# Kernel optimization log

Measured on AMD Instinct MI355X. Metric: run time of the kernel, lower is better.

The kernel has to match this reference:

```python
"""Two-layer hybrid bidirectional encoder trunk.

Layer 0 (even): RMSNorm -> one combined input projection partitioned among
  mixer A (short gated depthwise width-3 centred convolution, LFM2 style) and
  mixer B (chunked gMLP spatial gating unit, 128x128 position-mixing matrix per
  head group, full matrix since non-causal); each branch multiplied by its own
  SiLU gate path; branches concatenated -> one output projection -> residual.
Layer 1 (odd): RMSNorm -> one combined input projection partitioned among
  mixer C (RWKV-7 time mixing, forward and backward scans with separate
  token-shift / decay / in-context-rate parameters, summed) and mixer D
  (FNet-style real part of the 2-D DFT over (positions, group channels) followed
  by a per-group linear map); SiLU gates; concat -> output projection -> residual.
Final RMSNorm.

Input  x: (BATCH, SEQ, D_MODEL) float32
Output  : (BATCH, SEQ, D_MODEL)
"""
import jax, jax.numpy as jnp
from jax import lax

D_MODEL = 1024
BATCH = 2
SEQ = 8192
DEPTH = 2

N_EVEN = (DEPTH + 1) // 2
N_ODD = DEPTH // 2
RMS_EPS = 1e-6
A_WIDTH = D_MODEL
CONV_WIDTH = 3
B_WIDTH = D_MODEL
B_GROUPS = 8
CHUNK = 128
SGU_LN_EPS = 1e-5
C_WIDTH = D_MODEL
C_HEAD_DIM = 64
C_HEADS = C_WIDTH // C_HEAD_DIM
DECAY_LORA = 64
AAA_LORA = 64
GN_EPS = 64e-5
RWKV_STREAM = 3 * C_WIDTH + DECAY_LORA + AAA_LORA
RWKV_SPLITS = (C_WIDTH, 2 * C_WIDTH, 3 * C_WIDTH, 3 * C_WIDTH + DECAY_LORA)
D_WIDTH = D_MODEL // 2
D_GROUPS = 4
D_GROUP_DIM = D_WIDTH // D_GROUPS
EVEN_PROJ = 4 * A_WIDTH + 3 * B_WIDTH
EVEN_SPLITS = (A_WIDTH, 2 * A_WIDTH, 3 * A_WIDTH, 4 * A_WIDTH,
               4 * A_WIDTH + B_WIDTH, 4 * A_WIDTH + 2 * B_WIDTH)
ODD_PROJ = RWKV_STREAM + C_WIDTH + 2 * D_WIDTH
ODD_SPLITS = (RWKV_STREAM, RWKV_STREAM + C_WIDTH, RWKV_STREAM + C_WIDTH + D_WIDTH)


def rms_norm(x, g):
    xf = x.astype(jnp.float32)
    y = xf * lax.rsqrt(jnp.mean(xf * xf, axis=-1, keepdims=True) + RMS_EPS)
    return (y * g.astype(jnp.float32)).astype(x.dtype)


def layer_norm(x, g, b, eps):
    xf = x.astype(jnp.float32)
    mu = jnp.mean(xf, axis=-1, keepdims=True)
    var = jnp.mean(jnp.square(xf - mu), axis=-1, keepdims=True)
    y = (xf - mu) * lax.rsqrt(var + eps)
    return (y * g + b).astype(x.dtype)


def shift_prev(p):
    pad = [(0, 0)] * (p.ndim - 2) + [(1, 0), (0, 0)]
    return jnp.pad(p, pad)[..., :-1, :]


def shift_next(p):
    pad = [(0, 0)] * (p.ndim - 2) + [(0, 1), (0, 0)]
    return jnp.pad(p, pad)[..., 1:, :]


def short_conv_branch(h, gate_b, gate_c, conv_w):
    xc = gate_c * h
    y = conv_w[0] * shift_prev(xc) + conv_w[1] * xc + conv_w[2] * shift_next(xc)
    return gate_b * y


def chunked_sgu_branch(u, v, ln_g, ln_b, w_s, b_s):
    bsz, s, c = v.shape
    vn = layer_norm(v, ln_g, ln_b, SGU_LN_EPS)
    vc = vn.reshape(bsz, s // CHUNK, CHUNK, B_GROUPS, c // B_GROUPS)
    mixed = jnp.einsum('gij,bnjgd->bnigd', w_s, vc) + b_s.T[:, :, None]
    return u * mixed.reshape(bsz, s, c)


def wkv7_step(state, inp):
    r, w, k, v, a, b = inp
    sa = jnp.einsum('...ij,...j->...i', state, a)
    state = (state * w[..., None, :] + sa[..., :, None] * b[..., None, :]
             + v[..., :, None] * k[..., None, :])
    y = jnp.einsum('...ij,...j->...i', state, r)
    return state, y


def rwkv7_bidir_branch(p, mu, w0, w2, a0, a2, k_k, k_a, r_k, lnx_g, lnx_b):
    dtype = p.dtype
    bsz, s, _ = p.shape
    pf = p.astype(jnp.float32)
    shifted = jnp.stack([shift_prev(pf), shift_next(pf)])
    q = pf[None] + mu[:, None, None, :] * (shifted - pf[None])
    r, k, v, wd, ad = jnp.split(q, RWKV_SPLITS, axis=-1)
    z_w = w0[:, None, None, :] + jnp.einsum('dbsl,dlc->dbsc', jnp.tanh(wd), w2)
    decay = jnp.exp(-jnp.exp(-jax.nn.softplus(-z_w) - 0.5))
    a = jax.nn.sigmoid(a0[:, None, None, :] + jnp.einsum('dbsl,dlc->dbsc', ad, a2))
    heads = lambda t: t.reshape(t.shape[:3] + (C_HEADS, C_HEAD_DIM))
    kk = heads(k * k_k)
    kk = kk * lax.rsqrt(jnp.maximum(jnp.sum(kk * kk, axis=-1, keepdims=True), 1e-12))
    k = k * (1.0 + (a - 1.0) * k_a)
    r, k, v, decay, a = heads(r), heads(k), heads(v), heads(decay), heads(a)

    def to_scan(t):
        t = jnp.stack([t[0], jnp.flip(t[1], axis=1)])
        return jnp.moveaxis(t, 2, 0)

    init = jnp.zeros((2, bsz, C_HEADS, C_HEAD_DIM, C_HEAD_DIM), jnp.float32)
    xs = (to_scan(r), to_scan(decay), to_scan(k), to_scan(v), to_scan(-kk), to_scan(kk * a))
    _, y = lax.scan(wkv7_step, init, xs)
    y = jnp.moveaxis(y, 0, 2)
    y_sum = y[0] + jnp.flip(y[1], axis=1)
    out = layer_norm(y_sum, lnx_g.reshape(C_HEADS, C_HEAD_DIM),
                     lnx_b.reshape(C_HEADS, C_HEAD_DIM), GN_EPS)
    bonus = jnp.sum(r * k * r_k, axis=-1, keepdims=True) * v
    out = out + bonus[0] + bonus[1]
    return out.reshape(bsz, s, C_WIDTH).astype(dtype)


def fourier_branch(f, w_f):
    bsz, s, c = f.shape
    fg = f.reshape(bsz, s, D_GROUPS, D_GROUP_DIM).astype(jnp.float32)
    spec = jnp.fft.fft2(fg, axes=(1, 3), norm="ortho").real.astype(f.dtype)
    y = jnp.einsum('bsgd,gde->bsge', spec, w_f)
    return y.reshape(bsz, s, c)


def even_layer(h, w_in, conv_w, sgu_ln_g, sgu_ln_b, sgu_w, sgu_b, w_out):
    p = jnp.einsum('bsd,de->bse', h, w_in)
    xa, ba, ca, za, ub, vb, zb = jnp.split(p, EVEN_SPLITS, axis=-1)
    ya = short_conv_branch(xa, ba, ca, conv_w) * jax.nn.silu(za)
    yb = chunked_sgu_branch(ub, vb, sgu_ln_g, sgu_ln_b, sgu_w, sgu_b) * jax.nn.silu(zb)
    return jnp.einsum('bse,ed->bsd', jnp.concatenate([ya, yb], axis=-1), w_out)


def odd_layer(h, w_in, mu, w0, w2, a0, a2, k_k, k_a, r_k, lnx_g, lnx_b, fnet_w, w_out):
    p = jnp.einsum('bsd,de->bse', h, w_in)
    pc, zc, fd, zd = jnp.split(p, ODD_SPLITS, axis=-1)
    yc = rwkv7_bidir_branch(pc, mu, w0, w2, a0, a2, k_k, k_a, r_k, lnx_g, lnx_b) * jax.nn.silu(zc)
    yd = fourier_branch(fd, fnet_w) * jax.nn.silu(zd)
    return jnp.einsum('bse,ed->bsd', jnp.concatenate([yc, yd], axis=-1), w_out)


def setup_inputs(seed: int = 0) -> dict:
    key = jax.random.key(seed)
    ks = iter(jax.random.split(key, 32))
    nrm = lambda shape, scale: scale * jax.random.normal(next(ks), shape, jnp.float32)
    NE, NO = N_EVEN, N_ODD
    return {
        "x": nrm((BATCH, SEQ, D_MODEL), 1.0),
        "e_norm_g": 1.0 + nrm((NE, D_MODEL), 0.02),
        "e_w_in": nrm((NE, D_MODEL, EVEN_PROJ), D_MODEL ** -0.5),
        "e_conv_w": nrm((NE, CONV_WIDTH, A_WIDTH), CONV_WIDTH ** -0.5),
        "e_sgu_ln_g": 1.0 + nrm((NE, B_WIDTH), 0.02),
        "e_sgu_ln_b": nrm((NE, B_WIDTH), 0.02),
        "e_sgu_w": nrm((NE, B_GROUPS, CHUNK, CHUNK), CHUNK ** -0.5),
        "e_sgu_b": 1.0 + nrm((NE, B_GROUPS, CHUNK), 0.01),
        "e_w_out": nrm((NE, A_WIDTH + B_WIDTH, D_MODEL), (A_WIDTH + B_WIDTH) ** -0.5),
        "o_norm_g": 1.0 + nrm((NO, D_MODEL), 0.02),
        "o_w_in": nrm((NO, D_MODEL, ODD_PROJ), D_MODEL ** -0.5),
        "o_mu": jax.random.uniform(next(ks), (NO, 2, RWKV_STREAM), jnp.float32),
        "o_w0": nrm((NO, 2, C_WIDTH), 0.5),
        "o_w2": nrm((NO, 2, DECAY_LORA, C_WIDTH), 0.5 * DECAY_LORA ** -0.5),
        "o_a0": nrm((NO, 2, C_WIDTH), 0.1),
        "o_a2": nrm((NO, 2, AAA_LORA, C_WIDTH), 0.5 * AAA_LORA ** -0.5),
        "o_k_k": 0.85 + nrm((NO, C_WIDTH), 0.05),
        "o_k_a": 1.0 + nrm((NO, C_WIDTH), 0.05),
        "o_r_k": nrm((NO, C_HEADS, C_HEAD_DIM), 0.1),
        "o_lnx_g": 1.0 + nrm((NO, C_WIDTH), 0.02),
        "o_lnx_b": nrm((NO, C_WIDTH), 0.02),
        "o_fnet_w": nrm((NO, D_GROUPS, D_GROUP_DIM, D_GROUP_DIM), D_GROUP_DIM ** -0.5),
        "o_w_out": nrm((NO, C_WIDTH + D_WIDTH, D_MODEL), (C_WIDTH + D_WIDTH) ** -0.5),
        "final_norm_g": 1.0 + nrm((D_MODEL,), 0.02),
    }


def reference(x, e_norm_g, e_w_in, e_conv_w, e_sgu_ln_g, e_sgu_ln_b, e_sgu_w, e_sgu_b, e_w_out,
              o_norm_g, o_w_in, o_mu, o_w0, o_w2, o_a0, o_a2, o_k_k, o_k_a, o_r_k,
              o_lnx_g, o_lnx_b, o_fnet_w, o_w_out, final_norm_g):
    h = x
    for layer in range(DEPTH):
        i = layer // 2
        if layer % 2 == 0:
            h = h + even_layer(rms_norm(h, e_norm_g[i]), e_w_in[i], e_conv_w[i],
                               e_sgu_ln_g[i], e_sgu_ln_b[i], e_sgu_w[i], e_sgu_b[i], e_w_out[i])
        else:
            h = h + odd_layer(rms_norm(h, o_norm_g[i]), o_w_in[i], o_mu[i], o_w0[i], o_w2[i],
                              o_a0[i], o_a2[i], o_k_k[i], o_k_a[i], o_r_k[i],
                              o_lnx_g[i], o_lnx_b[i], o_fnet_w[i], o_w_out[i])
    return rms_norm(h, final_norm_g)
```

## Files before the change

kernel.hip:

```cpp
#include <hip/hip_runtime.h>
#include <hip/hip_cooperative_groups.h>
#include <cstdio>
#include <cstdint>
namespace cg = cooperative_groups;

#ifndef N_LAUNCH_MODE
#define N_LAUNCH_MODE 1
#endif

#ifndef REPMASK
#define REPMASK 0
#endif
#define LAS __attribute__((address_space(3)))
typedef _Float16 h16;
typedef _Float16 h16x8 __attribute__((ext_vector_type(8)));
typedef _Float16 h16x4 __attribute__((ext_vector_type(4)));
typedef float f32x2 __attribute__((ext_vector_type(2)));
typedef float f32x4 __attribute__((ext_vector_type(4)));
typedef float f32x16 __attribute__((ext_vector_type(16)));

constexpr int NTOK = 16384, DM = 1024, SEQ = 8192;
constexpr int LDS_MAIN = 131072;
constexpr int LDS_BYTES = LDS_MAIN + 16;
constexpr int NPHASE = 13;
constexpr size_t MiB = 1024 * 1024;
constexpr size_t WS_W1T = 0;
constexpr size_t WS_W2T = WS_W1T + (size_t)7168 * 1024 * 2;
constexpr size_t WS_W3T = WS_W2T + (size_t)1024 * 2048 * 2;
constexpr size_t WS_W4T = WS_W3T + (size_t)5376 * 1024 * 2;
constexpr size_t WS_STATS = 32 * MiB;
constexpr size_t WS_WSH = WS_STATS + 131072;
constexpr size_t WS_CWT = WS_WSH + 262144;
constexpr size_t WS_SBON = WS_CWT + 262144;
constexpr size_t WS_BAR = 35 * MiB;
constexpr size_t WS_XC = 36 * MiB, WS_G = 68 * MiB, WS_U = 100 * MiB, WS_V = 132 * MiB, WS_YCAT = 164 * MiB;
constexpr size_t WS_SPR = 0, WS_SPI = 232 * MiB;
constexpr size_t WS_O1 = 36 * MiB, WS_PC = 68 * MiB, WS_ZCD = 168 * MiB, WS_FD = 216 * MiB;

namespace pg8 {
constexpr int BM = 256, BK = 64, HALF = 128, HTB = HALF * BK * 2, STAGE_BYTES = 8 * HTB, NXCD = 8, WGM = 8;
__host__ __device__ __forceinline__ int lds_byte(int r, int c) { const int st = (r >> 4) * 2 + (c >> 5), rr = r & 15, cc = c & 31, ob = rr * 64 + cc * 2; return st * 1024 + (ob ^ (((ob >> 9) & 1) << 5)); }
__host__ __device__ __forceinline__ void stage_rc(int b, int& R, int& C) { const int st = b / 1024, sb = b % 1024, swz = sb ^ (((sb >> 9) & 1) << 5); R = (st >> 1) * 16 + swz / 64; C = (st & 1) * 32 + (swz % 64) / 2; }
struct Unit { int pm, pn; };
struct Gemm { const h16* A; const h16* Bt; int M, N, K; };
struct StaticOrder {
    int nM, nN, nwg, G, c;
    __host__ __device__ void init(int M, int N, int G_, int c_) { nM = M / BM; nN = N / BM; nwg = nM * nN; G = G_; c = c_; }
    __host__ __device__ bool next(int i, Unit& u) const {
        const long L = (long)i * G + c; if (L >= nwg) return false;
        int wgid = (int)L; { const int q = nwg / NXCD, r = nwg % NXCD, xcd = wgid % NXCD, off = wgid / NXCD; wgid = (xcd < r ? xcd * (q + 1) : r * (q + 1) + (xcd - r) * q) + off; }
        const int nig = WGM * nN, gid = wgid / nig, fm = gid * WGM, gsz = (nM - fm) < WGM ? (nM - fm) : WGM;
        u.pm = fm + ((wgid % nig) % gsz); u.pn = (wgid % nig) / gsz; return true;
    }
};
template <class Epi>
__device__ __forceinline__ void gemm_phase(LAS unsigned char* lds, const Gemm g, const StaticOrder& S, const Epi& E) {
    const int tid = threadIdx.x, wid = __builtin_amdgcn_readfirstlane(tid >> 6), lane = tid & 63, wr = wid >> 2, wc = wid & 3, fr = lane & 15, fq = lane >> 4;
    const int K = g.K, nt = K / BK;
    unsigned voffA[2], voffB[2];
// ... 204 lines not shown
    for (int j = 0; j < 4; ++j) { const f32x4 gg = *(const f32x4*)(g + 4 * lane + 256 * j); h16x4 o;
        o[0] = (h16)(v[j][0] * rs * gg[0]); o[1] = (h16)(v[j][1] * rs * gg[1]); o[2] = (h16)(v[j][2] * rs * gg[2]); o[3] = (h16)(v[j][3] * rs * gg[3]);
        *(h16x4*)(orow + 4 * lane + 256 * j) = o; }
}

__device__ __forceinline__ void phase0(const Params& p, LAS unsigned char* lds) {
    const int tid = threadIdx.x, lane = tid & 63, wave = tid >> 6;
    const int gw = blockIdx.x * 8 + wave, NGW = gridDim.x * 8;
    LAS float* scr = (LAS float*)(lds + wave * 8448);
    h16* W1T = (h16*)(p.ws + WS_W1T); h16* W2T = (h16*)(p.ws + WS_W2T); h16* W3T = (h16*)(p.ws + WS_W3T); h16* W4T = (h16*)(p.ws + WS_W4T);
    constexpr int I1 = 16 * 224, I2 = 32 * 32, I3 = 16 * 168, I4 = 24 * 32;
    for (int it = gw; it < I1 + I2 + I3 + I4; it += NGW) {
        int r = it;
        if (r < I1) { tr_item<1>(p.in[2], 1024, 7168, W1T, scr, r, 224, lane); continue; } r -= I1;
        if (r < I2) { tr_item<0>(p.in[8], 2048, 1024, W2T, scr, r, 32, lane); continue; } r -= I2;
        if (r < I3) { tr_item<2>(p.in[10], 1024, 5248, W3T, scr, r, 168, lane); continue; } r -= I3;
        tr_item<0>(p.in[22], 1536, 1024, W4T, scr, r, 32, lane);
    }
    h16* H0 = (h16*)p.out;
    for (int r = gw; r < NTOK; r += NGW) rms_row_f16(p.in[0] + (size_t)r * DM, nullptr, p.in[1], H0 + (size_t)r * DM, lane);
    const int gt = blockIdx.x * 512 + tid, NGT = gridDim.x * 512;
    h16* WSH = (h16*)(p.ws + WS_WSH);
    for (int i = gt; i < 8 * 128 * 128; i += NGT) WSH[i] = (h16)p.in[6][i];
    h16* CWT = (h16*)(p.ws + WS_CWT);
    const float* wf = p.in[21];
    for (int i = gt; i < 4 * 128 * 256; i += NGT) {
        const int k = i & 255, e = (i >> 8) & 127, g = i >> 15, d = k & 127; const bool sn = k >= 128;
        float s = 0.f;
        for (int dp = 0; dp < 128; ++dp) { const float fr = (float)((d * dp) & 127) * (1.f / 128.f);
            const float tw = sn ? __builtin_amdgcn_sinf(fr) : __builtin_amdgcn_cosf(fr);
            s += tw * wf[(g * 128 + dp) * 128 + e]; }
        CWT[i] = (h16)(s * 0.08838834764831845f);
    }
}

struct Epi1 {
    h16 *XC, *G, *U, *V;
    __device__ __forceinline__ void operator()(const f32x4 (&acc)[2][2][4][2], const pg8::Unit& u, int wr, int wc, int fr, int fq) const {
        const int T = u.pn; const int row0 = u.pm * 256 + wr * 64 + fr;
        if (T < 16) {
            const int ch = 64 * T + 16 * wc + 4 * fq;
#pragma unroll
            for (int ai = 0; ai < 2; ++ai)
#pragma unroll
                for (int m = 0; m < 4; ++m) { const size_t r = (size_t)(row0 + ai * 128 + m * 16);
                    const f32x4 xa = acc[ai][0][m][0], ba = acc[ai][0][m][1], ca = acc[ai][1][m][0], za = acc[ai][1][m][1];
                    h16x4 xc, gg;
#pragma unroll
                    for (int e = 0; e < 4; ++e) { xc[e] = (h16)(ca[e] * xa[e]); gg[e] = (h16)(ba[e] * silu_f(za[e])); }
                    *(h16x4*)(XC + r * 1024 + ch) = xc; *(h16x4*)(G + r * 1024 + ch) = gg; }
        } else if (T < 24) {
#pragma unroll
            for (int ai = 0; ai < 2; ++ai)
#pragma unroll
                for (int m = 0; m < 4; ++m) { const size_t r = (size_t)(row0 + ai * 128 + m * 16);
#pragma unroll
                    for (int n = 0; n < 2; ++n) { const int ch = 128 * (T - 16) + 32 * wc + 16 * n + 4 * fq;
                        const f32x4 ub = acc[ai][0][m][n], zb = acc[ai][1][m][n]; h16x4 o;
#pragma unroll
                        for (int e = 0; e < 4; ++e) o[e] = (h16)(ub[e] * silu_f(zb[e]));
                        *(h16x4*)(U + r * 1024 + ch) = o; } }
        } else {
#pragma unroll
            for (int ai = 0; ai < 2; ++ai)
#pragma unroll
                for (int m = 0; m < 4; ++m) { const size_t r = (size_t)(row0 + ai * 128 + m * 16);
#pragma unroll
                    for (int bj = 0; bj < 2; ++bj)
#pragma unroll
                        for (int n = 0; n < 2; ++n) { const int ch = 256 * (T - 24) + 128 * bj + 32 * wc + 16 * n + 4 * fq;
                            const f32x4 v = acc[ai][bj][m][n]; h16x4 o;
#pragma unroll
                            for (int e = 0; e < 4; ++e) o[e] = (h16)v[e];
                            *(h16x4*)(V + r * 1024 + ch) = o; } }
        }
    }
};
struct Epi2 {
    h16* O1;
    __device__ __forceinline__ void operator()(const f32x4 (&acc)[2][2][4][2], const pg8::Unit& u, int wr, int wc, int fr, int fq) const {
        const int row0 = u.pm * 256 + wr * 64 + fr, col0 = u.pn * 256 + wc * 32 + 4 * fq;
#pragma unroll
        for (int ai = 0; ai < 2; ++ai)
#pragma unroll
            for (int m = 0; m < 4; ++m) { const size_t r = (size_t)(row0 + ai * 128 + m * 16);
#pragma unroll
                for (int bj = 0; bj < 2; ++bj)
#pragma unroll
                    for (int n = 0; n < 2; ++n) { const f32x4 v = acc[ai][bj][m][n]; h16x4 o;
#pragma unroll
                        for (int e = 0; e < 4; ++e) o[e] = (h16)v[e];
                        *(h16x4*)(O1 + r * 1024 + col0 + bj * 128 + n * 16) = o; } }
    }
};
struct Epi3 {
    h16 *PC, *ZCD, *FD;
    __device__ __forceinline__ void operator()(const f32x4 (&acc)[2][2][4][2], const pg8::Unit& u, int wr, int wc, int fr, int fq) const {
        const int row0 = u.pm * 256 + wr * 64 + fr, col0 = u.pn * 256 + wc * 32 + 4 * fq;
#pragma unroll
        for (int bj = 0; bj < 2; ++bj)
#pragma unroll
            for (int n = 0; n < 2; ++n) { const int c = col0 + bj * 128 + n * 16;
                h16* base; size_t ld;
                if (c < 3200) { base = PC + c; ld = 3200; }
                else if (c < 4224) { base = ZCD + (c - 3200); ld = 1536; }
                else if (c < 4736) { base = FD + (c - 4224); ld = 512; }
                else if (c < 5248) { base = ZCD + 1024 + (c - 4736); ld = 1536; }
                else continue;
#pragma unroll
                for (int ai = 0; ai < 2; ++ai)
#pragma unroll
                    for (int m = 0; m < 4; ++m) { const size_t r = (size_t)(row0 + ai * 128 + m * 16); const f32x4 v = acc[ai][bj][m][n]; h16x4 o;
#pragma unroll
                        for (int e = 0; e < 4; ++e) o[e] = (h16)v[e];
                        *(h16x4*)(base + r * ld) = o; } }
    }
};
struct Epi4 {
    const float* X; const h16* O1; float* OUT;
    __device__ __forceinline__ void operator()(const f32x4 (&acc)[2][2][4][2], const pg8::Unit& u, int wr, int wc, int fr, int fq) const {
        const int row0 = u.pm * 256 + wr * 64 + fr, col0 = u.pn * 256 + wc * 32 + 4 * fq;
#pragma unroll
        for (int ai = 0; ai < 2; ++ai)
#pragma unroll
            for (int m = 0; m < 4; ++m) { const size_t r = (size_t)(row0 + ai * 128 + m * 16);
#pragma unroll
                for (int bj = 0; bj < 2; ++bj)
#pragma unroll
                    for (int n = 0; n < 2; ++n) { const size_t o = r * 1024 + col0 + bj * 128 + n * 16;
                        const f32x4 xv = *(const f32x4*)(X + o); const h16x4 ov = *(const h16x4*)(O1 + o); f32x4 v = acc[ai][bj][m][n];
                        v[0] += xv[0] + (float)ov[0]; v[1] += xv[1] + (float)ov[1]; v[2] += xv[2] + (float)ov[2]; v[3] += xv[3] + (float)ov[3];
                        *(f32x4*)(OUT + o) = v; } }
    }
};

__device__ __forceinline__ void phase_stats(const Params& p) {
    const int tid = threadIdx.x, lane = tid & 63, wave = tid >> 6;
    const int gw = blockIdx.x * 8 + wave, NGW = gridDim.x * 8;
    const h16* V = (const h16*)(p.ws + WS_V); float* ST = (float*)(p.ws + WS_STATS);
    for (int r = gw; r < NTOK; r += NGW) {
        const h16x8 a = *(const h16x8*)(V + (size_t)r * 1024 + 8 * lane), b = *(const h16x8*)(V + (size_t)r * 1024 + 512 + 8 * lane);
        float s = 0.f;
#pragma unroll
        for (int e = 0; e < 8; ++e) s += (float)a[e] + (float)b[e];
        const float mu = wave_sum(s) * (1.f / 1024.f); float q = 0.f;
#pragma unroll
        for (int e = 0; e < 8; ++e) { const float x = (float)a[e] - mu, y = (float)b[e] - mu; q += x * x + y * y; }
        const float rs = rsqrtf(wave_sum(q) * (1.f / 1024.f) + 1e-5f);
        if (lane == 0) { ST[2 * r] = mu; ST[2 * r + 1] = rs; }
    }
}

__device__ __forceinline__ void phase_mix0(const Params& p, LAS unsigned char* lds) {
    const int tid = threadIdx.x, lane = tid & 63, wave = tid >> 6;
    const h16* XC = (const h16*)(p.ws + WS_XC); const h16* G = (const h16*)(p.ws + WS_G); const h16* U = (const h16*)(p.ws + WS_U); const h16* V = (const h16*)(p.ws + WS_V);
// ... 1 lines not shown
    const float* cw = p.in[3];
    const int gt = blockIdx.x * 512 + tid, NGT = gridDim.x * 512;
    for (int idx = gt; idx < NTOK * 128; idx += NGT) {
        const int t = idx >> 7, c8 = (idx & 127) * 8, tp = t & (SEQ - 1);
        const h16x8 zero = {0, 0, 0, 0, 0, 0, 0, 0};
        const h16x8 x0 = *(const h16x8*)(XC + (size_t)t * 1024 + c8);
        const h16x8 xm = tp > 0 ? *(const h16x8*)(XC + (size_t)(t - 1) * 1024 + c8) : zero;
        const h16x8 xp = tp < SEQ - 1 ? *(const h16x8*)(XC + (size_t)(t + 1) * 1024 + c8) : zero;
        const h16x8 gg = *(const h16x8*)(G + (size_t)t * 1024 + c8);
        h16x8 o;
#pragma unroll
        for (int e = 0; e < 8; ++e) { const float y = cw[c8 + e] * (float)xm[e] + cw[1024 + c8 + e] * (float)x0[e] + cw[2048 + c8 + e] * (float)xp[e]; o[e] = (h16)(y * (float)gg[e]); }
        *(h16x8*)(YC + (size_t)t * 2048 + c8) = o;
    }
    const float* ST = (const float*)(p.ws + WS_STATS); const h16* WSH = (const h16*)(p.ws + WS_WSH);
    const float* lng = p.in[4]; const float* lnb = p.in[5]; const float* bs = p.in[7];
    LAS h16* vnT = (LAS h16*)lds;
    for (int it = blockIdx.x; it < 1024; it += gridDim.x) {
        const int g = it & 7, bn = it >> 3, t0 = bn * 128;
        __syncthreads();
#pragma unroll
        for (int q = 0; q < 4; ++q) { const int pc = tid + 512 * q, j = pc >> 4, d8 = (pc & 15) * 8;
            const h16x8 v = *(const h16x8*)(V + (size_t)(t0 + j) * 1024 + g * 128 + d8);
            const float mu = ST[2 * (t0 + j)], rs = ST[2 * (t0 + j) + 1];
#pragma unroll
            for (int e = 0; e < 8; ++e) vnT[(d8 + e) * 136 + j] = (h16)(((float)v[e] - mu) * rs * lng[g * 128 + d8 + e] + lnb[g * 128 + d8 + e]); }
        __syncthreads();
        const int itile = wave >> 1, dt0 = (wave & 1) * 2;
        f32x16 acc0, acc1;
#pragma unroll
        for (int e = 0; e < 16; ++e) { acc0[e] = 0.f; acc1[e] = 0.f; }
        const h16* Arow = WSH + ((size_t)g * 128 + itile * 32 + (lane & 31)) * 128 + 8 * (lane >> 5);
        const LAS h16* B0p = vnT + (dt0 * 32 + (lane & 31)) * 136 + 8 * (lane >> 5);
        const LAS h16* B1p = B0p + 32 * 136;
#pragma unroll
        for (int ks = 0; ks < 8; ++ks) {
            const h16x8 a = *(const h16x8*)(Arow + 16 * ks);
            const h16x8 b0 = *(const LAS h16x8*)(B0p + 16 * ks), b1 = *(const LAS h16x8*)(B1p + 16 * ks);
            acc0 = __builtin_amdgcn_mfma_f32_32x32x16_f16(a, b0, acc0, 0, 0, 0);
            acc1 = __builtin_amdgcn_mfma_f32_32x32x16_f16(a, b1, acc1, 0, 0, 0);
        }
#pragma unroll
        for (int r = 0; r < 16; ++r) { const int i = itile * 32 + (r & 3) + 8 * (r >> 2) + 4 * (lane >> 5); const size_t t = (size_t)(t0 + i);
            const float bias = bs[g * 128 + i];
            const int d0 = g * 128 + dt0 * 32 + (lane & 31);
            YC[t * 2048 + 1024 + d0] = (h16)((acc0[r] + bias) * (float)U[t * 1024 + d0]);
            YC[t * 2048 + 1024 + d0 + 32] = (h16)((acc1[r] + bias) * (float)U[t * 1024 + d0 + 32]); }
// ... 70 lines not shown

#define LDS_BAR() do { asm volatile("s_waitcnt lgkmcnt(0)" ::: "memory"); __builtin_amdgcn_s_barrier(); asm volatile("" ::: "memory"); } while (0)
#define LDS_WAIT() asm volatile("s_waitcnt lgkmcnt(0)" ::: "memory")
__device__ __forceinline__ void phase_scan(const Params& p, LAS unsigned char* lds) {
    const int tid = threadIdx.x, lane = tid & 63, wave = tid >> 6;
    const h16* PC = (const h16*)(p.ws + WS_PC);
    LAS h16* w2T = (LAS h16*)lds;
    LAS h16* a2T = w2T + 64 * 72;
    LAS unsigned char* priv = lds + 18432 + (wave & 3) * 4096;
    constexpr int SET_F = 5 * 2048 + 512;
    LAS float* OPS = (LAS float*)(lds + 18432 + 16384);
    LAS float* sYb = OPS + 2 * SET_F;
    for (int item = blockIdx.x; item < 256; item += gridDim.x) {
        const int xcd = item & 7, slot = item >> 3, gidx = xcd * 8 + (slot >> 2), q = slot & 3;
        const int dir = gidx >> 5, b = (gidx >> 4) & 1, h = gidx & 15;
        h16* Yd = (h16*)((unsigned char*)p.out + (size_t)dir * 32 * MiB);
        float* SB = (float*)(p.ws + WS_SBON) + (size_t)dir * NTOK * 16;
        const float* mu = p.in[11] + dir * 3200; const float* w0 = p.in[12] + dir * 1024 + 64 * h; const float* w2 = p.in[13] + (size_t)dir * 65536 + 64 * h;
        const float* a0 = p.in[14] + dir * 1024 + 64 * h; const float* a2 = p.in[15] + (size_t)dir * 65536 + 64 * h;
        const float* kkw = p.in[16] + 64 * h; const float* kaw = p.in[17] + 64 * h; const float* rkw = p.in[18] + 64 * h;
        __syncthreads();
        for (int i = tid; i < 4096; i += 512) { const int l = i >> 6, c = i & 63; w2T[c * 72 + l] = (h16)w2[l * 1024 + c]; a2T[c * 72 + l] = (h16)a2[l * 1024 + c]; }
        const int pw_ = wave & 3, s_sub = lane >> 3, c8 = (lane & 7) * 8, s_l = 8 * pw_ + s_sub;
        h16x8 mu_r8, mu_k8, mu_v8, mu_w8, mu_a8; float w0r[8], a0r[8], kkr[8], kar[8], rkr[8];
#pragma unroll
        for (int e = 0; e < 8; ++e) { mu_r8[e] = (h16)mu[64 * h + c8 + e]; mu_k8[e] = (h16)mu[1024 + 64 * h + c8 + e]; mu_v8[e] = (h16)mu[2048 + 64 * h + c8 + e]; mu_w8[e] = (h16)mu[3072 + c8 + e]; mu_a8[e] = (h16)mu[3136 + c8 + e];
            w0r[e] = w0[c8 + e]; a0r[e] = a0[c8 + e]; kkr[e] = kkw[c8 + e]; kar[e] = kaw[c8 + e]; rkr[e] = rkw[c8 + e]; }
        f32x2 S01 = {0.f, 0.f}, S23 = {0.f, 0.f};
        const int srow = 4 * (wave & 3) + (lane >> 4), j0 = 4 * (lane & 15);
        const h16x8 z8 = {0, 0, 0, 0, 0, 0, 0, 0};
        h16x8 pr, pk, pv, pw, pa, qr_, qk_, qv_, qw_, qa_;
#define SCAN_LOAD(chn) do { const int sg_ = (chn) * 32 + s_l; const int t_ = dir ? (SEQ - 1 - sg_) : sg_; \
            const size_t rowc_ = (size_t)(b * SEQ + t_) * 3200; const size_t rowp_ = (size_t)(b * SEQ + (dir ? t_ + 1 : t_ - 1)) * 3200; const bool hp_ = sg_ > 0; \
            pr = *(const h16x8*)(PC + rowc_ + 64 * h + c8); pk = *(const h16x8*)(PC + rowc_ + 1024 + 64 * h + c8); pv = *(const h16x8*)(PC + rowc_ + 2048 + 64 * h + c8); \
            pw = *(const h16x8*)(PC + rowc_ + 3072 + c8); pa = *(const h16x8*)(PC + rowc_ + 3136 + c8); \
            qr_ = hp_ ? *(const h16x8*)(PC + rowp_ + 64 * h + c8) : z8; qk_ = hp_ ? *(const h16x8*)(PC + rowp_ + 1024 + 64 * h + c8) : z8; qv_ = hp_ ? *(const h16x8*)(PC + rowp_ + 2048 + 64 * h + c8) : z8; \
            qw_ = hp_ ? *(const h16x8*)(PC + rowp_ + 3072 + c8) : z8; qa_ = hp_ ? *(const h16x8*)(PC + rowp_ + 3136 + c8) : z8; } while (0)
#define SCAN_YSTORE(chn) do { const int sg_ = (chn) * 32 + s_l; const int t_ = dir ? (SEQ - 1 - sg_) : sg_; \
            const f32x2 y2_ = *(const LAS f32x2*)(sYb + ((chn) & 1) * 512 + s_l * 16 + 2 * (lane & 7)); \
            typedef _Float16 h16x2_ __attribute__((ext_vector_type(2))); h16x2_ o_; o_[0] = (h16)y2_[0]; o_[1] = (h16)y2_[1]; \
            *(h16x2_*)(Yd + (size_t)(b * SEQ + t_) * 1024 + 64 * h + 16 * q + 2 * (lane & 7)) = o_; } while (0)
        if (wave >= 4) SCAN_LOAD(0);
        __syncthreads();
        for (int n = -1; n < SEQ / 32; ++n) {
            if (wave < 4) {
                if (n >= 0) {
                    __builtin_amdgcn_s_setprio(3);
                    const LAS float* sR = OPS + (n & 1) * SET_F + j0; const LAS float* sW = sR + 2048; const LAS float* sK = sW + 2048; const LAS float* sA = sK + 2048; const LAS float* sB = sA + 2048; const LAS float* sV = OPS + (n & 1) * SET_F + 10240;
                    LAS float* sY = sYb + (n & 1) * 512;
                    f32x4 a_ = *(const LAS f32x4*)(sA), w_ = *(const LAS f32x4*)(sW), b_ = *(const LAS f32x4*)(sB);
// ... 21 lines not shown
                            sa += dpp_f<0xB1>(sa); y += dpp_f<0xB1>(y);
                            sa += dpp_f<0x4E>(sa); y += dpp_f<0x4E>(y);
                            sa += dpp_f<0x141>(sa); y += dpp_f<0x141>(y);
                            sa += dpp_f<0x140>(sa); y += dpp_f<0x140>(y);
                            sY[((s - 1) & 31) * 16 + srow] = y;
                            const f32x2 sv = {sa, sa};
                            S01 = S01 * (f32x2){w_[0], w_[1]} + vv * (f32x2){k_[0], k_[1]};
                            S23 = S23 * (f32x2){w_[2], w_[3]} + vv * (f32x2){k_[2], k_[3]};
                            S01 = sv * (f32x2){b_[0], b_[1]} + S01;
                            S23 = sv * (f32x2){b_[2], b_[3]} + S23;
                            rp = r_;
                            a_ = a_n; w_ = w_n; b_ = b_n; k_ = k_n; r_ = r_n;
                        }
#pragma unroll
                        for (int u = 0; u < 4; ++u) vq[u] = vn[u];
                    }
                    { f32x2 yy = S01 * (f32x2){rp[0], rp[1]}; yy = S23 * (f32x2){rp[2], rp[3]} + yy; sY[31 * 16 + srow] = red16(yy[0] + yy[1]); }
                    __builtin_amdgcn_s_setprio(0);
                }
            } else {
                if (n + 1 < SEQ / 32) {
                    const int cn = n + 1;
                    const int sg = cn * 32 + s_l; const int t = dir ? (SEQ - 1 - sg) : sg;
                    float qr[8], qk[8], qv[8];
                    LAS h16* TWp = (LAS h16*)priv; LAS h16* QAp = TWp + 8 * 72;
                    { const h16x8 r8 = pr + mu_r8 * (qr_ - pr), k8 = pk + mu_k8 * (qk_ - pk), v8 = pv + mu_v8 * (qv_ - pv);
                      const h16x8 w8 = pw + mu_w8 * (qw_ - pw), a8 = pa + mu_a8 * (qa_ - pa);
                      h16x8 tw8;
#pragma unroll
                      for (int e = 0; e < 8; ++e) { qr[e] = (float)r8[e]; qk[e] = (float)k8[e]; qv[e] = (float)v8[e]; tw8[e] = (h16)tanh_f((float)w8[e]); }
                      *(LAS h16x8*)(TWp + s_sub * 72 + c8) = tw8; *(LAS h16x8*)(QAp + s_sub * 72 + c8) = a8; }
                    if (cn + 1 < SEQ / 32) SCAN_LOAD(cn + 1);
                    LDS_WAIT();
                    f32x4 accw[4], acca[4];
#pragma unroll
                    for (int ct = 0; ct < 4; ++ct) { accw[ct] = (f32x4){0.f, 0.f, 0.f, 0.f}; acca[ct] = (f32x4){0.f, 0.f, 0.f, 0.f}; }
#pragma unroll
                    for (int ks = 0; ks < 2; ++ks) {
                        const h16x8 atw = *(const LAS h16x8*)(TWp + (lane & 7) * 72 + 32 * ks + 8 * (lane >> 4));
                        const h16x8 aqa = *(const LAS h16x8*)(QAp + (lane & 7) * 72 + 32 * ks + 8 * (lane >> 4));
#pragma unroll
                        for (int ct = 0; ct < 4; ++ct) {
                            const h16x8 bw = *(const LAS h16x8*)(w2T + (16 * ct + (lane & 15)) * 72 + 32 * ks + 8 * (lane >> 4));
                            const h16x8 ba = *(const LAS h16x8*)(a2T + (16 * ct + (lane & 15)) * 72 + 32 * ks + 8 * (lane >> 4));
                            accw[ct] = __builtin_amdgcn_mfma_f32_16x16x32_f16(atw, bw, accw[ct], 0, 0, 0);
                            acca[ct] = __builtin_amdgcn_mfma_f32_16x16x32_f16(aqa, ba, acca[ct], 0, 0, 0);
                        }
                    }
                    LDS_WAIT();
                    { LAS float* Zd = (LAS float*)priv + (lane >> 5) * 512 + (4 * ((lane >> 4) & 1)) * 64 + (lane & 15);
#pragma unroll
                      for (int ct = 0; ct < 4; ++ct)
#pragma unroll
                          for (int r = 0; r < 4; ++r) Zd[r * 64 + 16 * ct] = (lane < 32) ? accw[ct][r] : acca[ct][r]; }
                    LDS_WAIT();
                    const LAS float* Zw = (const LAS float*)priv + s_sub * 64 + c8; const LAS float* Za = Zw + 512;
                    const f32x4 zw0 = *(const LAS f32x4*)Zw, zw1 = *(const LAS f32x4*)(Zw + 4), za0 = *(const LAS f32x4*)Za, za1 = *(const LAS f32x4*)(Za + 4);
                    LDS_WAIT();
                    float kk[8], av_[8], kn = 0.f, sbn = 0.f, kp[8], dec[8];
#pragma unroll
                    for (int e = 0; e < 8; ++e) { const float zw = (e < 4 ? zw0[e & 3] : zw1[e & 3]) + w0r[e], za = (e < 4 ? za0[e & 3] : za1[e & 3]) + a0r[e];
                        dec[e] = __expf(-0.6065306597126334f * sigmoid_f(zw)); av_[e] = sigmoid_f(za);
                        kk[e] = qk[e] * kkr[e]; kn += kk[e] * kk[e]; kp[e] = qk[e] * (1.f + (av_[e] - 1.f) * kar[e]); sbn += qr[e] * kp[e] * rkr[e]; }
                    kn = red8(kn); sbn = red8(sbn);
                    const float inv = rsqrtf(fmaxf(kn, 1e-12f));
                    LAS float* dR = OPS + (cn & 1) * SET_F + s_l * 64 + c8;
#pragma unroll
                    for (int hf = 0; hf < 2; ++hf) { f32x4 oR, oW, oK, oA, oB;
#pragma unroll
                        for (int e = 0; e < 4; ++e) { const int g = 4 * hf + e; const float kn_ = kk[g] * inv; oR[e] = qr[g]; oW[e] = dec[g]; oK[e] = kp[g]; oA[e] = -kn_; oB[e] = kn_ * av_[g]; }
                        *(LAS f32x4*)(dR + 4 * hf) = oR; *(LAS f32x4*)(dR + 2048 + 4 * hf) = oW; *(LAS f32x4*)(dR + 4096 + 4 * hf) = oK; *(LAS f32x4*)(dR + 6144 + 4 * hf) = oA; *(LAS f32x4*)(dR + 8192 + 4 * hf) = oB; }
                    if ((c8 >> 4) == q) { LAS float* dV = OPS + (cn & 1) * SET_F + 10240 + (c8 & 15) * 32 + s_l;
#pragma unroll
                        for (int e = 0; e < 8; ++e) dV[e * 32] = qv[e]; }
                    if (q == 0 && (lane & 7) == 0) SB[(size_t)(b * SEQ + t) * 16 + h] = sbn;
                }
                if (n >= 1) SCAN_YSTORE(n - 1);
            }
            LDS_BAR();
        }
        if (wave >= 4) SCAN_YSTORE(SEQ / 32 - 1);
#undef SCAN_LOAD
#undef SCAN_YSTORE
    }
}

__device__ __forceinline__ void phase_post(const Params& p) {
    const int tid = threadIdx.x;
    const h16* Y0 = (const h16*)p.out; const h16* Y1 = (const h16*)((const unsigned char*)p.out + 32 * MiB);
    const h16* PC = (const h16*)(p.ws + WS_PC); h16* ZCD = (h16*)(p.ws + WS_ZCD);
    const float* SB0 = (const float*)(p.ws + WS_SBON); const float* SB1 = SB0 + (size_t)NTOK * 16;
    const float* mu0 = p.in[11] + 2048; const float* mu1 = p.in[11] + 3200 + 2048;
    const float* lg = p.in[19]; const float* lb = p.in[20];
    const int gt = blockIdx.x * 512 + tid, NGT = gridDim.x * 512;
// ... 6 lines not shown
        const float mean = red16(s) * (1.f / 64.f); float q = 0.f;
#pragma unroll
        for (int e = 0; e < 4; ++e) { y[e] -= mean; q += y[e] * y[e]; }
        const float rs = rsqrtf(red16(q) * (1.f / 64.f) + 64e-5f);
        const h16x4 z4 = {0, 0, 0, 0};
        const h16x4 v0 = *(const h16x4*)(PC + (size_t)t * 3200 + 2048 + c);
        const h16x4 vm = tp > 0 ? *(const h16x4*)(PC + (size_t)(t - 1) * 3200 + 2048 + c) : z4;
        const h16x4 vp = tp < SEQ - 1 ? *(const h16x4*)(PC + (size_t)(t + 1) * 3200 + 2048 + c) : z4;
        const float s0 = SB0[(size_t)t * 16 + hh], s1 = SB1[(size_t)t * 16 + hh];
        const h16x4 zc = *(const h16x4*)(ZCD + (size_t)t * 1536 + c);
        h16x4 o;
#pragma unroll
        for (int e = 0; e < 4; ++e) { const float vv = (float)v0[e];
            const float vd0 = vv + mu0[c + e] * ((float)vm[e] - vv), vd1 = vv + mu1[c + e] * ((float)vp[e] - vv);
            const float val = y[e] * rs * lg[c + e] + lb[c + e] + s0 * vd0 + s1 * vd1;
            o[e] = (h16)(val * silu_f((float)zc[e])); }
        *(h16x4*)(ZCD + (size_t)t * 1536 + c) = o;
    }
}

__device__ __forceinline__ void phase_final(const Params& p) {
    const int tid = threadIdx.x, lane = tid & 63, wave = tid >> 6;
    const int gw = blockIdx.x * 8 + wave, NGW = gridDim.x * 8;
    const float* g = p.in[23];
    for (int r = gw; r < NTOK; r += NGW) {
        float* xr = p.out + (size_t)r * DM; f32x4 v[4]; float ss = 0.f;
#pragma unroll
        for (int j = 0; j < 4; ++j) { v[j] = *(const f32x4*)(xr + 4 * lane + 256 * j); ss += v[j][0] * v[j][0] + v[j][1] * v[j][1] + v[j][2] * v[j][2] + v[j][3] * v[j][3]; }
        const float rs = rsqrtf(wave_sum(ss) * (1.f / 1024.f) + 1e-6f);
#pragma unroll
        for (int j = 0; j < 4; ++j) { const f32x4 gg = *(const f32x4*)(g + 4 * lane + 256 * j); f32x4 o = v[j] * rs; o = o * gg; *(f32x4*)(xr + 4 * lane + 256 * j) = o; }
    }
}

__global__ void __launch_bounds__(512, 2) mega(Params p) {
    extern __shared__ __attribute__((aligned(16))) unsigned char smem[];
    LAS unsigned char* lds = (LAS unsigned char*)smem;
    cg::grid_group grid = cg::this_grid();
    unsigned char* ws = p.ws;
    const int lo = p.ph_lo, hi = p.ph_hi;
#define IN(k) (lo <= (k) && (k) < hi)
    volatile LAS unsigned* bst = (volatile LAS unsigned*)(lds + LDS_MAIN);
    if (threadIdx.x < 4) bst[threadIdx.x] = 0u;
    __syncthreads();
    const XcdBarrier bar = xcd_barrier_post((unsigned*)(ws + WS_BAR), bst);
    if (hi > 1000) grid.sync();
#define SEAM(k) do { if (IN(k) && IN((k) + 1)) { xcd_barrier(bar); if ((REPMASK >> 13) & 1) xcd_barrier(bar); } } while (0)
    if (IN(0)) for (int rep_ = 0; rep_ <= ((REPMASK >> 0) & 1); ++rep_) { phase0(p, lds); } SEAM(0);
    if (IN(1)) for (int rep_ = 0; rep_ <= ((REPMASK >> 1) & 1); ++rep_) { pg8::Gemm g{(const h16*)p.out, (const h16*)(ws + WS_W1T), NTOK, 7168, 1024}; pg8::StaticOrder S; S.init(NTOK, 7168, gridDim.x, blockIdx.x);
                 Epi1 E{(h16*)(ws + WS_XC), (h16*)(ws + WS_G), (h16*)(ws + WS_U), (h16*)(ws + WS_V)}; pg8::gemm_phase<Epi1>(lds, g, S, E); } SEAM(1);
    if (IN(2)) for (int rep_ = 0; rep_ <= ((REPMASK >> 2) & 1); ++rep_) { phase_stats(p); } SEAM(2);
    if (IN(3)) for (int rep_ = 0; rep_ <= ((REPMASK >> 3) & 1); ++rep_) { phase_mix0(p, lds); } SEAM(3);
    if (IN(4)) for (int rep_ = 0; rep_ <= ((REPMASK >> 4) & 1); ++rep_) { pg8::Gemm g{(const h16*)(ws + WS_YCAT), (const h16*)(ws + WS_W2T), NTOK, 1024, 2048}; pg8::StaticOrder S; S.init(NTOK, 1024, gridDim.x, blockIdx.x);
                 Epi2 E{(h16*)(ws + WS_O1)}; pg8::gemm_phase<Epi2>(lds, g, S, E); } SEAM(4);
    if (IN(5)) for (int rep_ = 0; rep_ <= ((REPMASK >> 5) & 1); ++rep_) { phase_norm1(p); } SEAM(5);
    if (IN(6)) for (int rep_ = 0; rep_ <= ((REPMASK >> 6) & 1); ++rep_) { pg8::Gemm g{(const h16*)p.out, (const h16*)(ws + WS_W3T), NTOK, 5376, 1024}; pg8::StaticOrder S; S.init(NTOK, 5376, gridDim.x, blockIdx.x);
                 Epi3 E{(h16*)(ws + WS_PC), (h16*)(ws + WS_ZCD), (h16*)(ws + WS_FD)}; pg8::gemm_phase<Epi3>(lds, g, S, E); } SEAM(6);
    if (IN(7)) for (int rep_ = 0; rep_ <= ((REPMASK >> 7) & 1); ++rep_) { phase_fft(p, lds); }
    if (IN(8)) for (int rep_ = 0; rep_ <= ((REPMASK >> 8) & 1); ++rep_) { phase_scan(p, lds); } SEAM(8);
    if (IN(9)) for (int rep_ = 0; rep_ <= ((REPMASK >> 9) & 1); ++rep_) { phase_fnet_out(p); }
    if (IN(10)) for (int rep_ = 0; rep_ <= ((REPMASK >> 10) & 1); ++rep_) { phase_post(p); } SEAM(10);
    if (IN(11)) for (int rep_ = 0; rep_ <= ((REPMASK >> 11) & 1); ++rep_) { pg8::Gemm g{(const h16*)(ws + WS_ZCD), (const h16*)(ws + WS_W4T), NTOK, 1024, 1536}; pg8::StaticOrder S; S.init(NTOK, 1024, gridDim.x, blockIdx.x);
                  Epi4 E{p.in[0], (const h16*)(ws + WS_O1), p.out}; pg8::gemm_phase<Epi4>(lds, g, S, E); } SEAM(11);
    if (IN(12)) for (int rep_ = 0; rep_ <= ((REPMASK >> 12) & 1); ++rep_) { phase_final(p); }
}

extern "C" void kernel_launch(void* const* d_in, const int* in_sizes, int n_in, void* d_out, int out_size, void* d_ws, size_t ws_size, hipStream_t stream) {
    static int grid = 0;
    if (grid == 0) {
        int dev = 0, cus = 0, per_cu = 0;
        hipGetDevice(&dev);
        hipDeviceGetAttribute(&cus, hipDeviceAttributeMultiprocessorCount, dev);
        if (hipFuncSetAttribute((const void*)mega, hipFuncAttributeMaxDynamicSharedMemorySize, LDS_BYTES) != hipSuccess) fprintf(stderr, "kernel_launch: hipFuncSetAttribute failed\n");
        hipOccupancyMaxActiveBlocksPerMultiprocessor(&per_cu, (const void*)mega, 512, LDS_BYTES);
        if (per_cu < 1) { fprintf(stderr, "kernel_launch: occupancy query says %d blocks per CU\n", per_cu); per_cu = 1; }
        (void)hipGetLastError();
        grid = cus;
        if (grid < 64) grid = 64;
    }
    if (hipMemsetAsync((unsigned char*)d_ws + WS_BAR, 0, XCD_BAR_WORDS * 4, stream) != hipSuccess) fprintf(stderr, "kernel_launch: memset of the barrier words failed\n");
    Params p{};
    for (int i = 0; i < 24; ++i) p.in[i] = (const float*)d_in[i];
    p.out = (float*)d_out; p.ws = (unsigned char*)d_ws;
#if N_LAUNCH_MODE == 1
    p.ph_lo = 0; p.ph_hi = NPHASE;
    void* args[] = {&p};
// ... 7 lines not shown
```

Baseline: 1.846 ms.

## Fuse SGU layernorm stats into GEMM epilogue, defer residual, pack scan math

```diff
diff --git a/kernel.hip b/kernel.hip
--- a/kernel.hip
+++ b/kernel.hip
@@ -35,6 +35,7 @@
 constexpr size_t WS_BAR = 35 * MiB;
 constexpr size_t WS_XC = 36 * MiB, WS_G = 68 * MiB, WS_U = 100 * MiB, WS_V = 132 * MiB, WS_YCAT = 164 * MiB;
 constexpr size_t WS_SPR = 0, WS_SPI = 232 * MiB;
+constexpr size_t WS_O2 = 68 * MiB;
 constexpr size_t WS_O1 = 36 * MiB, WS_PC = 68 * MiB, WS_ZCD = 168 * MiB, WS_FD = 216 * MiB;
 
 namespace pg8 {
@@ -285,6 +286,7 @@
     const int gt = blockIdx.x * 512 + tid, NGT = gridDim.x * 512;
     h16* WSH = (h16*)(p.ws + WS_WSH);
     for (int i = gt; i < 8 * 128 * 128; i += NGT) WSH[i] = (h16)p.in[6][i];
+    { float* STZ = (float*)(p.ws + WS_STATS); for (int i = gt; i < 2 * NTOK; i += NGT) STZ[i] = 0.f; }
     h16* CWT = (h16*)(p.ws + WS_CWT);
     const float* wf = p.in[21];
     for (int i = gt; i < 4 * 128 * 256; i += NGT) {
@@ -298,7 +300,7 @@
 }
 
 struct Epi1 {
-    h16 *XC, *G, *U, *V;
+    h16 *XC, *G, *U, *V; float* st;
     __device__ __forceinline__ void operator()(const f32x4 (&acc)[2][2][4][2], const pg8::Unit& u, int wr, int wc, int fr, int fq) const {
         const int T = u.pn; const int row0 = u.pm * 256 + wr * 64 + fr;
         if (T < 16) {
@@ -327,15 +329,17 @@
 #pragma unroll
             for (int ai = 0; ai < 2; ++ai)
 #pragma unroll
-                for (int m = 0; m < 4; ++m) { const size_t r = (size_t)(row0 + ai * 128 + m * 16);
+                for (int m = 0; m < 4; ++m) { const size_t r = (size_t)(row0 + ai * 128 + m * 16); float s1 = 0.f, s2 = 0.f;
 #pragma unroll
                     for (int bj = 0; bj < 2; ++bj)
 #pragma unroll
                         for (int n = 0; n < 2; ++n) { const int ch = 256 * (T - 24) + 128 * bj + 32 * wc + 16 * n + 4 * fq;
                             const f32x4 v = acc[ai][bj][m][n]; h16x4 o;
 #pragma unroll
-                            for (int e = 0; e < 4; ++e) o[e] = (h16)v[e];
-                            *(h16x4*)(V + r * 1024 + ch) = o; } }
+                            for (int e = 0; e < 4; ++e) { o[e] = (h16)v[e]; const float f = (float)o[e]; s1 += f; s2 += f * f; }
+                            *(h16x4*)(V + r * 1024 + ch) = o; }
+                    s1 += __shfl_xor(s1, 16); s2 += __shfl_xor(s2, 16); s1 += __shfl_xor(s1, 32); s2 += __shfl_xor(s2, 32);
+                    if (fq == 0) { atomicAdd(st + 2 * r, s1); atomicAdd(st + 2 * r + 1, s2); } }
         }
     }
 };
@@ -380,7 +384,7 @@
     }
 };
 struct Epi4 {
-    const float* X; const h16* O1; float* OUT;
+    h16* O2;
     __device__ __forceinline__ void operator()(const f32x4 (&acc)[2][2][4][2], const pg8::Unit& u, int wr, int wc, int fr, int fq) const {
         const int row0 = u.pm * 256 + wr * 64 + fr, col0 = u.pn * 256 + wc * 32 + 4 * fq;
 #pragma unroll
@@ -390,10 +394,10 @@
 #pragma unroll
                 for (int bj = 0; bj < 2; ++bj)
 #pragma unroll
-                    for (int n = 0; n < 2; ++n) { const size_t o = r * 1024 + col0 + bj * 128 + n * 16;
-                        const f32x4 xv = *(const f32x4*)(X + o); const h16x4 ov = *(const h16x4*)(O1 + o); f32x4 v = acc[ai][bj][m][n];
-                        v[0] += xv[0] + (float)ov[0]; v[1] += xv[1] + (float)ov[1]; v[2] += xv[2] + (float)ov[2]; v[3] += xv[3] + (float)ov[3];
-                        *(f32x4*)(OUT + o) = v; } }
+                    for (int n = 0; n < 2; ++n) { const f32x4 v = acc[ai][bj][m][n]; h16x4 o;
+#pragma unroll
+                        for (int e = 0; e < 4; ++e) o[e] = (h16)v[e];
+                        *(h16x4*)(O2 + r * 1024 + col0 + bj * 128 + n * 16) = o; } }
     }
 };
 
@@ -441,7 +445,7 @@
 #pragma unroll
         for (int q = 0; q < 4; ++q) { const int pc = tid + 512 * q, j = pc >> 4, d8 = (pc & 15) * 8;
             const h16x8 v = *(const h16x8*)(V + (size_t)(t0 + j) * 1024 + g * 128 + d8);
-            const float mu = ST[2 * (t0 + j)], rs = ST[2 * (t0 + j) + 1];
+            const float mu = ST[2 * (t0 + j)] * (1.f / 1024.f), rs = rsqrtf(fmaxf(ST[2 * (t0 + j) + 1] * (1.f / 1024.f) - mu * mu, 0.f) + 1e-5f);
 #pragma unroll
             for (int e = 0; e < 8; ++e) vnT[(d8 + e) * 136 + j] = (h16)(((float)v[e] - mu) * rs * lng[g * 128 + d8 + e] + lnb[g * 128 + d8 + e]); }
         __syncthreads();
@@ -558,10 +562,10 @@
         __syncthreads();
         for (int i = tid; i < 4096; i += 512) { const int l = i >> 6, c = i & 63; w2T[c * 72 + l] = (h16)w2[l * 1024 + c]; a2T[c * 72 + l] = (h16)a2[l * 1024 + c]; }
         const int pw_ = wave & 3, s_sub = lane >> 3, c8 = (lane & 7) * 8, s_l = 8 * pw_ + s_sub;
-        h16x8 mu_r8, mu_k8, mu_v8, mu_w8, mu_a8; float w0r[8], a0r[8], kkr[8], kar[8], rkr[8];
+        h16x8 mu_r8, mu_k8, mu_v8, mu_w8, mu_a8; f32x2 w0r[4], a0r[4], kkr[4], kar[4], omk[4], rkr[4];
 #pragma unroll
         for (int e = 0; e < 8; ++e) { mu_r8[e] = (h16)mu[64 * h + c8 + e]; mu_k8[e] = (h16)mu[1024 + 64 * h + c8 + e]; mu_v8[e] = (h16)mu[2048 + 64 * h + c8 + e]; mu_w8[e] = (h16)mu[3072 + c8 + e]; mu_a8[e] = (h16)mu[3136 + c8 + e];
-            w0r[e] = w0[c8 + e]; a0r[e] = a0[c8 + e]; kkr[e] = kkw[c8 + e]; kar[e] = kaw[c8 + e]; rkr[e] = rkw[c8 + e]; }
+            w0r[e >> 1][e & 1] = w0[c8 + e]; a0r[e >> 1][e & 1] = a0[c8 + e]; kkr[e >> 1][e & 1] = kkw[c8 + e]; kar[e >> 1][e & 1] = kaw[c8 + e]; omk[e >> 1][e & 1] = 1.f - kaw[c8 + e]; rkr[e >> 1][e & 1] = rkw[c8 + e]; }
         f32x2 S01 = {0.f, 0.f}, S23 = {0.f, 0.f};
         const int srow = 4 * (wave & 3) + (lane >> 4), j0 = 4 * (lane & 15);
         const h16x8 z8 = {0, 0, 0, 0, 0, 0, 0, 0};
@@ -629,13 +633,18 @@
                 if (n + 1 < SEQ / 32) {
                     const int cn = n + 1;
                     const int sg = cn * 32 + s_l; const int t = dir ? (SEQ - 1 - sg) : sg;
-                    float qr[8], qk[8], qv[8];
+                    f32x2 qr[4], qk[4]; float qv[8];
                     LAS h16* TWp = (LAS h16*)priv; LAS h16* QAp = TWp + 8 * 72;
                     { const h16x8 r8 = pr + mu_r8 * (qr_ - pr), k8 = pk + mu_k8 * (qk_ - pk), v8 = pv + mu_v8 * (qv_ - pv);
                       const h16x8 w8 = pw + mu_w8 * (qw_ - pw), a8 = pa + mu_a8 * (qa_ - pa);
                       h16x8 tw8;
 #pragma unroll
-                      for (int e = 0; e < 8; ++e) { qr[e] = (float)r8[e]; qk[e] = (float)k8[e]; qv[e] = (float)v8[e]; tw8[e] = (h16)tanh_f((float)w8[e]); }
+                      for (int pi = 0; pi < 4; ++pi) { qr[pi] = (f32x2){(float)r8[2 * pi], (float)r8[2 * pi + 1]}; qk[pi] = (f32x2){(float)k8[2 * pi], (float)k8[2 * pi + 1]};
+                          qv[2 * pi] = (float)v8[2 * pi]; qv[2 * pi + 1] = (float)v8[2 * pi + 1];
+                          const f32x2 tx = (f32x2){(float)w8[2 * pi], (float)w8[2 * pi + 1]} * 2.8853900817779268f;
+                          const f32x2 dn = (f32x2){__builtin_amdgcn_exp2f(tx[0]), __builtin_amdgcn_exp2f(tx[1])} + 1.f;
+                          const f32x2 th = (f32x2){__builtin_amdgcn_rcpf(dn[0]), __builtin_amdgcn_rcpf(dn[1])} * -2.f + 1.f;
+                          tw8[2 * pi] = (h16)th[0]; tw8[2 * pi + 1] = (h16)th[1]; }
                       *(LAS h16x8*)(TWp + s_sub * 72 + c8) = tw8; *(LAS h16x8*)(QAp + s_sub * 72 + c8) = a8; }
                     if (cn + 1 < SEQ / 32) SCAN_LOAD(cn + 1);
                     LDS_WAIT();
@@ -664,19 +673,31 @@
                     const LAS float* Zw = (const LAS float*)priv + s_sub * 64 + c8; const LAS float* Za = Zw + 512;
                     const f32x4 zw0 = *(const LAS f32x4*)Zw, zw1 = *(const LAS f32x4*)(Zw + 4), za0 = *(const LAS f32x4*)Za, za1 = *(const LAS f32x4*)(Za + 4);
                     LDS_WAIT();
-                    float kk[8], av_[8], kn = 0.f, sbn = 0.f, kp[8], dec[8];
-#pragma unroll
-                    for (int e = 0; e < 8; ++e) { const float zw = (e < 4 ? zw0[e & 3] : zw1[e & 3]) + w0r[e], za = (e < 4 ? za0[e & 3] : za1[e & 3]) + a0r[e];
-                        dec[e] = __expf(-0.6065306597126334f * sigmoid_f(zw)); av_[e] = sigmoid_f(za);
-                        kk[e] = qk[e] * kkr[e]; kn += kk[e] * kk[e]; kp[e] = qk[e] * (1.f + (av_[e] - 1.f) * kar[e]); sbn += qr[e] * kp[e] * rkr[e]; }
-                    kn = red8(kn); sbn = red8(sbn);
-                    const float inv = rsqrtf(fmaxf(kn, 1e-12f));
+                    f32x2 kk[4], av_[4], kp[4], dec[4], kn2 = {0.f, 0.f}, sb2 = {0.f, 0.f};
+#pragma unroll
+                    for (int pi = 0; pi < 4; ++pi) {
+                        const f32x2 zw = (pi < 2 ? (f32x2){zw0[2 * pi], zw0[2 * pi + 1]} : (f32x2){zw1[2 * pi - 4], zw1[2 * pi - 3]}) + w0r[pi];
+                        const f32x2 za = (pi < 2 ? (f32x2){za0[2 * pi], za0[2 * pi + 1]} : (f32x2){za1[2 * pi - 4], za1[2 * pi - 3]}) + a0r[pi];
+                        const f32x2 tw_ = zw * -1.4426950408889634f, ta_ = za * -1.4426950408889634f;
+                        const f32x2 dw = (f32x2){__builtin_amdgcn_exp2f(tw_[0]), __builtin_amdgcn_exp2f(tw_[1])} + 1.f, da = (f32x2){__builtin_amdgcn_exp2f(ta_[0]), __builtin_amdgcn_exp2f(ta_[1])} + 1.f;
+                        const f32x2 sw = (f32x2){__builtin_amdgcn_rcpf(dw[0]), __builtin_amdgcn_rcpf(dw[1])} * -0.8750387749225136f;
+                        dec[pi] = (f32x2){__builtin_amdgcn_exp2f(sw[0]), __builtin_amdgcn_exp2f(sw[1])};
+                        av_[pi] = (f32x2){__builtin_amdgcn_rcpf(da[0]), __builtin_amdgcn_rcpf(da[1])};
+                        kk[pi] = qk[pi] * kkr[pi]; kn2 = kk[pi] * kk[pi] + kn2;
+                        kp[pi] = qk[pi] * (av_[pi] * kar[pi] + omk[pi]);
+                        sb2 = (qr[pi] * kp[pi]) * rkr[pi] + sb2; }
+                    const float kn = red8(kn2[0] + kn2[1]), sbn = red8(sb2[0] + sb2[1]);
+                    const float ninv = -rsqrtf(fmaxf(kn, 1e-12f));
                     LAS float* dR = OPS + (cn & 1) * SET_F + s_l * 64 + c8;
 #pragma unroll
-                    for (int hf = 0; hf < 2; ++hf) { f32x4 oR, oW, oK, oA, oB;
-#pragma unroll
-                        for (int e = 0; e < 4; ++e) { const int g = 4 * hf + e; const float kn_ = kk[g] * inv; oR[e] = qr[g]; oW[e] = dec[g]; oK[e] = kp[g]; oA[e] = -kn_; oB[e] = kn_ * av_[g]; }
-                        *(LAS f32x4*)(dR + 4 * hf) = oR; *(LAS f32x4*)(dR + 2048 + 4 * hf) = oW; *(LAS f32x4*)(dR + 4096 + 4 * hf) = oK; *(LAS f32x4*)(dR + 6144 + 4 * hf) = oA; *(LAS f32x4*)(dR + 8192 + 4 * hf) = oB; }
+                    for (int hf = 0; hf < 2; ++hf) {
+                        const f32x2 na0 = kk[2 * hf] * ninv, na1 = kk[2 * hf + 1] * ninv;
+                        const f32x2 nb0 = na0 * av_[2 * hf], nb1 = na1 * av_[2 * hf + 1];
+                        *(LAS f32x4*)(dR + 4 * hf) = (f32x4){qr[2 * hf][0], qr[2 * hf][1], qr[2 * hf + 1][0], qr[2 * hf + 1][1]};
+                        *(LAS f32x4*)(dR + 2048 + 4 * hf) = (f32x4){dec[2 * hf][0], dec[2 * hf][1], dec[2 * hf + 1][0], dec[2 * hf + 1][1]};
+                        *(LAS f32x4*)(dR + 4096 + 4 * hf) = (f32x4){kp[2 * hf][0], kp[2 * hf][1], kp[2 * hf + 1][0], kp[2 * hf + 1][1]};
+                        *(LAS f32x4*)(dR + 6144 + 4 * hf) = (f32x4){na0[0], na0[1], na1[0], na1[1]};
+                        *(LAS f32x4*)(dR + 8192 + 4 * hf) = (f32x4){-nb0[0], -nb0[1], -nb1[0], -nb1[1]}; }
                     if ((c8 >> 4) == q) { LAS float* dV = OPS + (cn & 1) * SET_F + 10240 + (c8 & 15) * 32 + s_l;
 #pragma unroll
                         for (int e = 0; e < 8; ++e) dV[e * 32] = qv[e]; }
@@ -729,14 +750,18 @@
 __device__ __forceinline__ void phase_final(const Params& p) {
     const int tid = threadIdx.x, lane = tid & 63, wave = tid >> 6;
     const int gw = blockIdx.x * 8 + wave, NGW = gridDim.x * 8;
-    const float* g = p.in[23];
+    const float* g = p.in[23]; const h16* O1 = (const h16*)(p.ws + WS_O1); const h16* O2 = (const h16*)(p.ws + WS_O2);
     for (int r = gw; r < NTOK; r += NGW) {
-        float* xr = p.out + (size_t)r * DM; f32x4 v[4]; float ss = 0.f;
-#pragma unroll
-        for (int j = 0; j < 4; ++j) { v[j] = *(const f32x4*)(xr + 4 * lane + 256 * j); ss += v[j][0] * v[j][0] + v[j][1] * v[j][1] + v[j][2] * v[j][2] + v[j][3] * v[j][3]; }
+        const float* xr = p.in[0] + (size_t)r * DM; float* orow = p.out + (size_t)r * DM; f32x4 v[4]; float ss = 0.f;
+#pragma unroll
+        for (int j = 0; j < 4; ++j) { v[j] = *(const f32x4*)(xr + 4 * lane + 256 * j);
+            const h16x4 a = *(const h16x4*)(O1 + (size_t)r * DM + 4 * lane + 256 * j), b = *(const h16x4*)(O2 + (size_t)r * DM + 4 * lane + 256 * j);
+#pragma unroll
+            for (int e = 0; e < 4; ++e) v[j][e] += (float)a[e] + (float)b[e];
+            ss += v[j][0] * v[j][0] + v[j][1] * v[j][1] + v[j][2] * v[j][2] + v[j][3] * v[j][3]; }
         const float rs = rsqrtf(wave_sum(ss) * (1.f / 1024.f) + 1e-6f);
 #pragma unroll
-        for (int j = 0; j < 4; ++j) { const f32x4 gg = *(const f32x4*)(g + 4 * lane + 256 * j); f32x4 o = v[j] * rs; o = o * gg; *(f32x4*)(xr + 4 * lane + 256 * j) = o; }
+        for (int j = 0; j < 4; ++j) { const f32x4 gg = *(const f32x4*)(g + 4 * lane + 256 * j); f32x4 o = v[j] * rs; o = o * gg; *(f32x4*)(orow + 4 * lane + 256 * j) = o; }
     }
 }
 
@@ -755,8 +780,7 @@
 #define SEAM(k) do { if (IN(k) && IN((k) + 1)) { xcd_barrier(bar); if ((REPMASK >> 13) & 1) xcd_barrier(bar); } } while (0)
     if (IN(0)) for (int rep_ = 0; rep_ <= ((REPMASK >> 0) & 1); ++rep_) { phase0(p, lds); } SEAM(0);
     if (IN(1)) for (int rep_ = 0; rep_ <= ((REPMASK >> 1) & 1); ++rep_) { pg8::Gemm g{(const h16*)p.out, (const h16*)(ws + WS_W1T), NTOK, 7168, 1024}; pg8::StaticOrder S; S.init(NTOK, 7168, gridDim.x, blockIdx.x);
-                 Epi1 E{(h16*)(ws + WS_XC), (h16*)(ws + WS_G), (h16*)(ws + WS_U), (h16*)(ws + WS_V)}; pg8::gemm_phase<Epi1>(lds, g, S, E); } SEAM(1);
-    if (IN(2)) for (int rep_ = 0; rep_ <= ((REPMASK >> 2) & 1); ++rep_) { phase_stats(p); } SEAM(2);
+                 Epi1 E{(h16*)(ws + WS_XC), (h16*)(ws + WS_G), (h16*)(ws + WS_U), (h16*)(ws + WS_V), (float*)(ws + WS_STATS)}; pg8::gemm_phase<Epi1>(lds, g, S, E); } SEAM(1);
     if (IN(3)) for (int rep_ = 0; rep_ <= ((REPMASK >> 3) & 1); ++rep_) { phase_mix0(p, lds); } SEAM(3);
     if (IN(4)) for (int rep_ = 0; rep_ <= ((REPMASK >> 4) & 1); ++rep_) { pg8::Gemm g{(const h16*)(ws + WS_YCAT), (const h16*)(ws + WS_W2T), NTOK, 1024, 2048}; pg8::StaticOrder S; S.init(NTOK, 1024, gridDim.x, blockIdx.x);
                  Epi2 E{(h16*)(ws + WS_O1)}; pg8::gemm_phase<Epi2>(lds, g, S, E); } SEAM(4);
@@ -768,7 +792,7 @@
     if (IN(9)) for (int rep_ = 0; rep_ <= ((REPMASK >> 9) & 1); ++rep_) { phase_fnet_out(p); }
     if (IN(10)) for (int rep_ = 0; rep_ <= ((REPMASK >> 10) & 1); ++rep_) { phase_post(p); } SEAM(10);
     if (IN(11)) for (int rep_ = 0; rep_ <= ((REPMASK >> 11) & 1); ++rep_) { pg8::Gemm g{(const h16*)(ws + WS_ZCD), (const h16*)(ws + WS_W4T), NTOK, 1024, 1536}; pg8::StaticOrder S; S.init(NTOK, 1024, gridDim.x, blockIdx.x);
-                  Epi4 E{p.in[0], (const h16*)(ws + WS_O1), p.out}; pg8::gemm_phase<Epi4>(lds, g, S, E); } SEAM(11);
+                  Epi4 E{(h16*)(ws + WS_O2)}; pg8::gemm_phase<Epi4>(lds, g, S, E); } SEAM(11);
     if (IN(12)) for (int rep_ = 0; rep_ <= ((REPMASK >> 12) & 1); ++rep_) { phase_final(p); }
 }
 
```

After: 1.803 ms. 1.02x faster.
